# Kernel optimization log

Measured on AMD Instinct MI355X. Metric: run time of the kernel, lower is better.

Reference implementation:

```python
import math
import jax, jax.numpy as jnp
from jax import lax

D_MODEL = 2048
BATCH = 4
SEQ = 2048
DEPTH = 4
DEC_BATCH = 32
DEC_SEQ = 1

N_A_LAYERS = DEPTH // 2
N_B_LAYERS = DEPTH - N_A_LAYERS
DN_HEAD_DIM = 128
DN_QK_HEADS = D_MODEL // 128
DN_V_HEADS = 2 * DN_QK_HEADS
DN_KEY_DIM = DN_QK_HEADS * DN_HEAD_DIM
DN_VAL_DIM = DN_V_HEADS * DN_HEAD_DIM
DN_CONV_DIM = 2 * DN_KEY_DIM + DN_VAL_DIM
DN_CONV_W = 4
DN_CHUNK = 64
DN_IN_DIM = DN_CONV_DIM + DN_VAL_DIM + 2 * DN_V_HEADS
SWA_HEAD_DIM = 64
SWA_HEADS = D_MODEL // SWA_HEAD_DIM
SWA_KV_HEADS = SWA_HEADS // 8
SWA_GROUP = SWA_HEADS // SWA_KV_HEADS
SWA_Q_DIM = SWA_HEADS * SWA_HEAD_DIM
SWA_KV_DIM = SWA_KV_HEADS * SWA_HEAD_DIM
WINDOW = 128
ATTN_SCALE = SWA_HEAD_DIM ** -0.5
REL_BUCKETS = 32
REL_MAX_DIST = 128
D_FF = -(-8 * D_MODEL // (3 * 256)) * 256
EPS = 1e-6


def rms_norm(x, g):
    x32 = x.astype(jnp.float32)
    y = x32 * lax.rsqrt(jnp.mean(x32 * x32, axis=-1, keepdims=True) + EPS)
    return (y * g.astype(jnp.float32)).astype(x.dtype)


def l2_normalize(x):
    x32 = x.astype(jnp.float32)
    return x32 * lax.rsqrt(jnp.sum(x32 * x32, axis=-1, keepdims=True) + EPS)


def swiglu_ffn(h, w_gate_up, w_down):
    gate, up = jnp.split(h @ w_gate_up, 2, axis=-1)
    return (jax.nn.silu(gate) * up) @ w_down


def gated_delta_chunked(q, k, v, g, beta):
    B, L, H, dk = q.shape
    dv = v.shape[-1]
    C = DN_CHUNK
    N = L // C
    def to_chunks(t):
        return jnp.moveaxis(t.reshape((B, N, C, H) + t.shape[3:]), 3, 1)
    q, k, v, g, beta = (to_chunks(t) for t in (q, k, v, g, beta))
    gc = jnp.cumsum(g, axis=-1)
    idx = jnp.arange(C)
    incl = idx[:, None] >= idx[None, :]
    strict = idx[:, None] > idx[None, :]
    diff = gc[..., :, None] - gc[..., None, :]
    decay = jnp.where(incl, jnp.exp(jnp.where(incl, diff, 0.0)), 0.0)
    kb = k * beta[..., None]
    a_mat = jnp.where(strict, jnp.einsum('bhnid,bhnjd->bhnij', kb, k) * decay, 0.0)
    eye = jnp.eye(C, dtype=jnp.float32)
    t_mat = lax.linalg.triangular_solve(a_mat + eye, jnp.broadcast_to(eye, a_mat.shape),
                                        left_side=True, lower=True)
    u = t_mat @ (v * beta[..., None])
    w = t_mat @ (kb * jnp.exp(gc)[..., None])
    intra = jnp.einsum('bhnid,bhnjd->bhnij', q, k) * decay
    g_last = gc[..., -1]
    q_dec = q * jnp.exp(gc)[..., None]
    k_dec = k * jnp.exp(g_last[..., None] - gc)[..., None]

    def chunk_step(S, xs):
        u_n, w_n, q_n, intra_n, k_n, gl_n = xs
        v_new = u_n - w_n @ S
        o_n = q_n @ S + intra_n @ v_new
        S = S * jnp.exp(gl_n)[..., None, None] + jnp.einsum('bhcd,bhce->bhde', k_n, v_new)
        return S, o_n

    xs = tuple(jnp.moveaxis(t, 2, 0) for t in (u, w, q_dec, intra, k_dec, g_last))
    S0 = jnp.zeros((B, H, dk, dv), jnp.float32)
    S, o = lax.scan(chunk_step, S0, xs)
    o = jnp.moveaxis(o, 0, 2).reshape(B, H, L, dv).transpose(0, 2, 1, 3)
    return o, S


def gated_delta_recurrent(q, k, v, g, beta, S0):
    def token_step(S, xs):
        q_t, k_t, v_t, g_t, b_t = xs
        S = S * jnp.exp(g_t)[..., None, None]
        kv_mem = jnp.einsum('bhde,bhd->bhe', S, k_t)
        S = S + jnp.einsum('bhd,bhe->bhde', k_t, (v_t - kv_mem) * b_t[..., None])
        return S, jnp.einsum('bhde,bhd->bhe', S, q_t)
    xs = tuple(jnp.moveaxis(t, 1, 0) for t in (q, k, v, g, beta))
    S, o = lax.scan(token_step, S0, xs)
    return jnp.moveaxis(o, 0, 1), S


def deltanet_mixer(h, conv_prev, S0, w_in, conv_w, a_log, dt_bias, gnorm, w_out):
    B, L, _ = h.shape
    proj = h @ w_in
    o1 = DN_CONV_DIM
    o2 = o1 + DN_VAL_DIM
    o3 = o2 + DN_V_HEADS
    qkv_raw, z, b_raw, a_raw = proj[..., :o1], proj[..., o1:o2], proj[..., o2:o3], proj[..., o3:]
    if conv_prev is None:
        prev = jnp.zeros((B, DN_CONV_W - 1, DN_CONV_DIM), qkv_raw.dtype)
    else:
        prev = conv_prev.astype(qkv_raw.dtype)
    x_ext = jnp.concatenate([prev, qkv_raw], axis=1)
    conv = x_ext[:, 0:L] * conv_w[0]
    for j in range(1, DN_CONV_W):
        conv = conv + x_ext[:, j:j + L] * conv_w[j]
    qkv = jax.nn.silu(conv)
    rep = DN_V_HEADS // DN_QK_HEADS
    q = qkv[..., :DN_KEY_DIM].reshape(B, L, DN_QK_HEADS, DN_HEAD_DIM)
    k = qkv[..., DN_KEY_DIM:2 * DN_KEY_DIM].reshape(B, L, DN_QK_HEADS, DN_HEAD_DIM)
    v = qkv[..., 2 * DN_KEY_DIM:].reshape(B, L, DN_V_HEADS, DN_HEAD_DIM).astype(jnp.float32)
    q = jnp.repeat(l2_normalize(q) * DN_HEAD_DIM ** -0.5, rep, axis=2)
    k = jnp.repeat(l2_normalize(k), rep, axis=2)
    beta = jax.nn.sigmoid(b_raw.astype(jnp.float32))
    g = -jnp.exp(a_log.astype(jnp.float32)) * jax.nn.softplus(a_raw.astype(jnp.float32) + dt_bias.astype(jnp.float32))
    if S0 is None:
        o, S = gated_delta_chunked(q, k, v, g, beta)
    else:
        o, S = gated_delta_recurrent(q, k, v, g, beta, S0.astype(jnp.float32))
    z = z.reshape(B, L, DN_V_HEADS, DN_HEAD_DIM).astype(jnp.float32)
    o = rms_norm(o, gnorm) * jax.nn.silu(z)
    y = o.astype(h.dtype).reshape(B, L, DN_VAL_DIM) @ w_out
    return y, x_ext[:, -(DN_CONV_W - 1):], S


def t5_bucket(dist):
    d = jnp.maximum(dist, 0)
    max_exact = REL_BUCKETS // 2
    large = max_exact + (jnp.log(jnp.maximum(d, max_exact).astype(jnp.float32) / max_exact)
                         / math.log(REL_MAX_DIST / max_exact)
                         * (REL_BUCKETS - max_exact)).astype(jnp.int32)
    return jnp.where(d < max_exact, d, jnp.minimum(large, REL_BUCKETS - 1))


def sink_attention(q, k, v, dist, valid, rel_bias, sinks):
    s = jnp.einsum('...qkgd,...ckd->...kgqc', q, k, preferred_element_type=jnp.float32) * ATTN_SCALE
    bias = jnp.moveaxis(rel_bias[t5_bucket(dist)], -1, 0).reshape((SWA_KV_HEADS, SWA_GROUP) + dist.shape)
    s = jnp.where(valid, s + bias.astype(jnp.float32), -jnp.inf)
    sink = sinks.astype(jnp.float32).reshape(SWA_KV_HEADS, SWA_GROUP)[:, :, None, None]
    m = jnp.maximum(jnp.max(s, axis=-1, keepdims=True), sink)
    p = jnp.exp(s - m)
    p = p / (jnp.sum(p, axis=-1, keepdims=True) + jnp.exp(sink - m))
    return jnp.einsum('...kgqc,...ckd->...qkgd', p.astype(v.dtype), v)


def swa_prompt(q, k, v, rel_bias, sinks):
    B, L = q.shape[:2]
    nb = L // WINDOW
    qb = q.reshape(B, nb, WINDOW, SWA_KV_HEADS, SWA_GROUP, SWA_HEAD_DIM)
    pad = ((0, 0), (WINDOW, 0), (0, 0), (0, 0))
    kp = jnp.pad(k, pad).reshape(B, nb + 1, WINDOW, SWA_KV_HEADS, SWA_HEAD_DIM)
    vp = jnp.pad(v, pad).reshape(B, nb + 1, WINDOW, SWA_KV_HEADS, SWA_HEAD_DIM)
    kb = jnp.concatenate([kp[:, :-1], kp[:, 1:]], axis=2)
    vb = jnp.concatenate([vp[:, :-1], vp[:, 1:]], axis=2)
    qi = jnp.arange(WINDOW)[:, None]
    ci = jnp.arange(2 * WINDOW)[None, :]
    dist = qi + WINDOW - ci
    key_pos = jnp.arange(nb)[:, None, None] * WINDOW - WINDOW + ci
    valid = (dist >= 0) & (dist < WINDOW) & (key_pos >= 0)
    o = sink_attention(qb, kb, vb, dist, valid[:, None, None], rel_bias, sinks)
    return o.reshape(B, L, SWA_Q_DIM)


def swa_sample(q, k_all, v_all, rel_bias, sinks):
    B, T = q.shape[:2]
    Tk = k_all.shape[1]
    qi = jnp.arange(T)[:, None]
    ci = jnp.arange(Tk)[None, :]
    dist = qi + (Tk - T) - ci
    valid = (dist >= 0) & (dist < WINDOW)
    o = sink_attention(q, k_all, v_all, dist, valid, rel_bias, sinks)
    return o.reshape(B, T, SWA_Q_DIM)


def trunk(x, prompt, state_delta, state_conv, cache_k_win, cache_v_win,
          norm_mix, norm_ffn, w_in_a, conv_w_a, a_log, dt_bias, gnorm_a, w_out_a,
          norm_kv, w_kv, w_q_b, w_o_b, sinks, rel_bias, w_gate_up, w_down, norm_final):
    B, L, _ = x.shape
    new_delta, new_conv = [], []
    for i in range(N_A_LAYERS):
        h = rms_norm(x, norm_mix[i])
        y, conv_buf, S = deltanet_mixer(h, None if prompt else state_conv[i],
                                        None if prompt else state_delta[i],
                                        w_in_a[i], conv_w_a[i], a_log[i], dt_bias[i],
                                        gnorm_a[i], w_out_a[i])
        x = x + y
        x = x + swiglu_ffn(rms_norm(x, norm_ffn[i]), w_gate_up[i], w_down[i])
        new_delta.append(S)
        new_conv.append(conv_buf)
    kv = rms_norm(x, norm_kv) @ w_kv
    k_new = kv[..., :SWA_KV_DIM].reshape(B, L, SWA_KV_HEADS, SWA_HEAD_DIM)
    v_new = kv[..., SWA_KV_DIM:].reshape(B, L, SWA_KV_HEADS, SWA_HEAD_DIM)
    if prompt:
        k_all, v_all = k_new, v_new
    else:
        k_all = jnp.concatenate([cache_k_win.astype(k_new.dtype), k_new], axis=1)
        v_all = jnp.concatenate([cache_v_win.astype(v_new.dtype), v_new], axis=1)
    for j in range(N_B_LAYERS):
        i = N_A_LAYERS + j
        h = rms_norm(x, norm_mix[i])
        q = (h @ w_q_b[j]).reshape(B, L, SWA_KV_HEADS, SWA_GROUP, SWA_HEAD_DIM)
        if prompt:
            o = swa_prompt(q, k_all, v_all, rel_bias, sinks[j])
        else:
            o = swa_sample(q, k_all, v_all, rel_bias, sinks[j])
        x = x + o @ w_o_b[j]
        x = x + swiglu_ffn(rms_norm(x, norm_ffn[i]), w_gate_up[i], w_down[i])
    y = rms_norm(x, norm_final)
    return y, jnp.stack(new_delta), jnp.stack(new_conv), k_all[:, -WINDOW:], v_all[:, -WINDOW:]


def setup_inputs(seed: int = 0) -> dict:
    key = jax.random.key(seed)
    ks = jax.random.split(key, 24)
    def nrm(k, shape, scale):
        return jax.random.normal(k, shape, jnp.float32) * scale
    D = D_MODEL
    dt = jnp.exp(jax.random.uniform(ks[11], (N_A_LAYERS, DN_V_HEADS), jnp.float32,
                                    minval=math.log(1e-3), maxval=math.log(1e-1)))
    return {
        'x_prompt': nrm(ks[0], (BATCH, SEQ, D), 1.0),
        'x_sample': nrm(ks[1], (DEC_BATCH, DEC_SEQ, D), 1.0),
        'state_delta': nrm(ks[2], (N_A_LAYERS, DEC_BATCH, DN_V_HEADS, DN_HEAD_DIM, DN_HEAD_DIM), 0.05),
        'state_conv': nrm(ks[3], (N_A_LAYERS, DEC_BATCH, DN_CONV_W - 1, DN_CONV_DIM), 1.0),
        'cache_k_win': nrm(ks[4], (DEC_BATCH, WINDOW, SWA_KV_HEADS, SWA_HEAD_DIM), 1.0),
        'cache_v_win': nrm(ks[5], (DEC_BATCH, WINDOW, SWA_KV_HEADS, SWA_HEAD_DIM), 1.0),
# ... rest of the reference not shown
```

## Files before the change

kernel.hip:

```cpp
#include <hip/hip_runtime.h>
#include <cstdio>
#include <cstdint>
#include <cmath>
namespace pg8 {
#define PG8_LAS __attribute__((address_space(3)))
typedef unsigned short bf16_t;
typedef short bf16x8 __attribute__((ext_vector_type(8)));
typedef float f32x4 __attribute__((ext_vector_type(4)));
typedef unsigned u32x4 __attribute__((ext_vector_type(4)));
constexpr int BM = 256, BK = 64, HALF = 128, HTB = HALF * BK * 2  , STAGE_BYTES = 8 * HTB, NXCD = 8, WGM = 8;

__host__ __device__ __forceinline__ int lds_byte(int r, int c) { const int st = (r >> 4) * 2 + (c >> 5), rr = r & 15, cc = c & 31, ob = rr * 64 + cc * 2; return st * 1024 + (ob ^ (((ob >> 9) & 1) << 5)); }
__host__ __device__ __forceinline__ void stage_rc(int b, int& R, int& C) { const int st = b / 1024, sb = b % 1024, swz = sb ^ (((sb >> 9) & 1) << 5); R = (st >> 1) * 16 + swz / 64; C = (st & 1) * 32 + (swz % 64) / 2; }
__host__ __device__ __forceinline__ int perm32(int rho) { const int n = rho >> 4, i = rho & 15; return 8 * (i >> 2) + 4 * n + (i & 3); }

struct Unit { int pm, pn; };
struct Gemm { const bf16_t* A; const bf16_t* Bt; int M, N, K; };

struct StaticOrder {
    int nM, nN, nwg, G, c, lim;
    __host__ __device__ void init(int M, int N, int G_, int c_) { nM = M / BM; nN = N / BM; nwg = nM * nN; G = G_; c = c_; lim = nwg; }
    __host__ __device__ void map(int L, Unit& u) const {
        int wgid = L; { const int q = nwg / NXCD, r = nwg % NXCD, xcd = wgid % NXCD, off = wgid / NXCD; wgid = (xcd < r ? xcd * (q + 1) : r * (q + 1) + (xcd - r) * q) + off; }
        const int nig = WGM * nN, gid = wgid / nig, fm = gid * WGM, gsz = (nM - fm) < WGM ? (nM - fm) : WGM;
// ... 196 lines not shown

#define GAS __attribute__((address_space(1)))
#define LAS __attribute__((address_space(3)))
typedef unsigned short bf16_t;
typedef unsigned u32x4 __attribute__((ext_vector_type(4)));
typedef unsigned u32x2 __attribute__((ext_vector_type(2)));
typedef float f32x4 __attribute__((ext_vector_type(4)));
typedef float f32x16 __attribute__((ext_vector_type(16)));
typedef short bf16x8 __attribute__((ext_vector_type(8)));
typedef short bf16x4 __attribute__((ext_vector_type(4)));
#define LDS_WAIT() asm volatile("s_waitcnt lgkmcnt(0)" ::: "memory")
#define VM_WAIT() asm volatile("s_waitcnt vmcnt(0)" ::: "memory")
#define MFMA16(a, b, c) __builtin_amdgcn_mfma_f32_16x16x32_bf16((a), (b), (c), 0, 0, 0)
#define MFMA32(a, b, c) __builtin_amdgcn_mfma_f32_32x32x16_bf16((a), (b), (c), 0, 0, 0)

__device__ __forceinline__ float bf2f(bf16_t v) { return __uint_as_float((unsigned)v << 16); }
typedef float f32x2_t __attribute__((ext_vector_type(2))); typedef __bf16 bf16x2_t __attribute__((ext_vector_type(2)));
__device__ __forceinline__ unsigned pk2(float lo, float hi) { const f32x2_t v = {lo, hi}; const bf16x2_t b = __builtin_convertvector(v, bf16x2_t); return __builtin_bit_cast(unsigned, b); }
__device__ __forceinline__ bf16_t f2bf(float f) { return (bf16_t)(pk2(f, 0.f) & 0xffffu); }
__device__ __forceinline__ float fast_exp2(float x) { return __builtin_amdgcn_exp2f(x); }
__device__ __forceinline__ float fast_exp(float x) { return __builtin_amdgcn_exp2f(x * LOG2E); }
__device__ __forceinline__ float fast_rcp(float x) { return __builtin_amdgcn_rcpf(x); }
__device__ __forceinline__ float silu_f(float x) { return x * fast_rcp(1.0f + fast_exp(-x)); }
__device__ __forceinline__ float fast_rsq(float x) { return __builtin_amdgcn_rsqf(x); }
__device__ __forceinline__ float fast_log2(float x) { return __builtin_amdgcn_logf(x); }
__device__ __forceinline__ float sigmoid_f(float x) { return fast_rcp(1.0f + fast_exp(-x)); }
__device__ __forceinline__ float softplus_f(float x) { return x > 15.f ? x : fast_log2(1.0f + fast_exp(x)) * 0.6931471805599453f; }
__device__ __forceinline__ float rinv_of(float ssq) { return fast_rsq(ssq * (1.0f / D) + EPS); }
__device__ __forceinline__ float wave_sum(float v) {
#pragma unroll
    for (int o = 1; o < 64; o <<= 1) v += __shfl_xor(v, o);
    return v;
}
__device__ __forceinline__ float rinv_row4(const float* ssqp, int row, int fq) {
    const f32x4* p = (const f32x4*)(ssqp + (size_t)row * 32 + 8 * fq); const f32x4 a = p[0], b = p[1];
    float s = ((a[0] + a[1]) + (a[2] + a[3])) + ((b[0] + b[1]) + (b[2] + b[3]));
    s += __shfl_xor(s, 16); s += __shfl_xor(s, 32);
    return rinv_of(s);
}
__device__ __forceinline__ float rinv_row_full(const float* ssqp, int row) {
    const f32x4* p = (const f32x4*)(ssqp + (size_t)row * 32); float s = 0.f;
#pragma unroll
    for (int i = 0; i < 8; ++i) { const f32x4 a = p[i]; s += (a[0] + a[1]) + (a[2] + a[3]); }
    return rinv_of(s);
}
__device__ __forceinline__ int crow32(int r, int hi) { return (r & 3) + 8 * (r >> 2) + 4 * hi; }

namespace pg8 {
struct EpiProj {
    static constexpr bool PERM = true, AFTER_DRAIN = false;
    bf16_t* O; int ldc; const float* ssq; int silu_from;
    __device__ __forceinline__ void operator()(const f32x4 (&acc)[2][2][4][2], const Unit& u, int wr, int wc, int fr, int fq) const {
        asm volatile("" : "+v"(fr), "+v"(fq));
        const int row0 = u.pm * BM + wr * 64 + fr, col0 = u.pn * BM + wc * 32 + 8 * fq;
#pragma unroll
        for (int ai = 0; ai < 2; ++ai)
#pragma unroll
            for (int m = 0; m < 4; ++m) { const int row = row0 + ai * HALF + m * 16; const float ri = rinv_row4(ssq, row, fq); bf16_t* rowp = O + (size_t)row * ldc + col0;
#pragma unroll
                for (int bj = 0; bj < 2; ++bj) { f32x4 v0 = acc[ai][bj][m][0] * ri, v1 = acc[ai][bj][m][1] * ri;
                    if (u.pn >= silu_from) {
#pragma unroll
                        for (int e = 0; e < 4; ++e) { v0[e] = silu_f(v0[e]); v1[e] = silu_f(v1[e]); } }
                    u32x4 w; w.x = cvt_pk_bf16(v0[0], v0[1]); w.y = cvt_pk_bf16(v0[2], v0[3]); w.z = cvt_pk_bf16(v1[0], v1[1]); w.w = cvt_pk_bf16(v1[2], v1[3]);
                    *(u32x4*)(rowp + bj * HALF) = w; } }
    }
};
struct EpiRes {
    static constexpr bool PERM = true, AFTER_DRAIN = false;
    const float* base; float* X; bf16_t* XB; float* ssq;
    __device__ __forceinline__ void operator()(const f32x4 (&acc)[2][2][4][2], const Unit& u, int wr, int wc, int fr, int fq) const {
        asm volatile("" : "+v"(fr), "+v"(fq));
        const int row0 = u.pm * BM + wr * 64 + fr, col0 = u.pn * BM + wc * 32 + 8 * fq;
#pragma unroll
        for (int ai = 0; ai < 2; ++ai)
#pragma unroll
            for (int m = 0; m < 4; ++m) { const int row = row0 + ai * HALF + m * 16; const size_t off = (size_t)row * D + col0; float s = 0.f;
#pragma unroll
                for (int bj = 0; bj < 2; ++bj) { const f32x4 b0 = *(const f32x4*)(base + off + bj * HALF), b1 = *(const f32x4*)(base + off + bj * HALF + 4);
                    const f32x4 v0 = acc[ai][bj][m][0] + b0, v1 = acc[ai][bj][m][1] + b1;
                    *(f32x4*)(X + off + bj * HALF) = v0; *(f32x4*)(X + off + bj * HALF + 4) = v1;
                    u32x4 w; w.x = cvt_pk_bf16(v0[0], v0[1]); w.y = cvt_pk_bf16(v0[2], v0[3]); w.z = cvt_pk_bf16(v1[0], v1[1]); w.w = cvt_pk_bf16(v1[2], v1[3]);
                    *(u32x4*)(XB + off + bj * HALF) = w;
                    s += (v0[0] * v0[0] + v0[1] * v0[1]) + (v0[2] * v0[2] + v0[3] * v0[3]) + (v1[0] * v1[0] + v1[1] * v1[1]) + (v1[2] * v1[2] + v1[3] * v1[3]); }
                s += __shfl_xor(s, 16); s += __shfl_xor(s, 32);
                if (fq == 0) ssq[(size_t)row * 32 + u.pn * 4 + wc] = s; }
    }
};
template <bool HALFM> struct EpiSwigluT {
    static constexpr bool PERM = true, AFTER_DRAIN = false;
    bf16_t* O; const float* ssq;
    __device__ __forceinline__ void operator()(const f32x4 (&acc)[2][2][4][2], const Unit& u, int wr, int wc, int fr, int fq) const {
        asm volatile("" : "+v"(fr), "+v"(fq));
        const int row0 = u.pm * (HALFM ? HALF : BM) + wr * 64 + fr, col0 = u.pn * HALF + wc * 32 + 8 * fq;
#pragma unroll
        for (int ai = 0; ai < (HALFM ? 1 : 2); ++ai)
#pragma unroll
            for (int m = 0; m < 4; ++m) { const int row = row0 + ai * HALF + m * 16; const float ri = rinv_row4(ssq, row, fq); float o[8];
#pragma unroll
                for (int n = 0; n < 2; ++n)
#pragma unroll
                    for (int e = 0; e < 4; ++e) { const float g = acc[ai][0][m][n][e] * ri, up = acc[ai][1][m][n][e] * ri; o[4 * n + e] = silu_f(g) * up; }
                u32x4 w; w.x = cvt_pk_bf16(o[0], o[1]); w.y = cvt_pk_bf16(o[2], o[3]); w.z = cvt_pk_bf16(o[4], o[5]); w.w = cvt_pk_bf16(o[6], o[7]);
                *(u32x4*)(O + (size_t)row * FF + col0) = w; }
    }
};
template <bool HALFM> struct EpiQKVT {
    static constexpr bool PERM = true, AFTER_DRAIN = false;
    bf16_t* Q; bf16_t* KB; bf16_t* VT; float* kwin; float* vwin; const float* ssq;
    __device__ __forceinline__ void operator()(const f32x4 (&acc)[2][2][4][2], const Unit& u, int wr, int wc, int fr, int fq) const {
        asm volatile("" : "+v"(fr), "+v"(fq));
        const int row0 = u.pm * (HALFM ? HALF : BM) + wr * 64 + fr, cl0 = wc * 32 + 8 * fq;
#pragma unroll
        for (int ai = 0; ai < (HALFM ? 1 : 2); ++ai)
#pragma unroll
            for (int m = 0; m < 4; ++m) { const int row = row0 + ai * HALF + m * 16; const float ri = rinv_row4(ssq, row, fq); const int b = row >> 11, t = row & 2047;
#pragma unroll
                for (int bj = 0; bj < 2; ++bj) { const f32x4 v0 = acc[ai][bj][m][0] * ri, v1 = acc[ai][bj][m][1] * ri; const int cl = cl0 + bj * HALF;
// ... 44 lines not shown
typedef const float* const __attribute__((address_space(4)))* KP_T;
constexpr int CV_IN = 32 * 192, CV_BA = 32, CV_OUT = 64 * 32, CV_GU = 32 * 176, CV_DN = 88 * 32, CV_KV = 32 * 8, CV_Q = 32 * 32;
constexpr int CV_A = CV_IN + CV_BA + CV_OUT + CV_GU + CV_DN;
constexpr int CV_B0 = CV_KV + 2 * CV_Q + CV_GU + CV_DN;
constexpr int CV_B1 = 2 * CV_Q + CV_GU + CV_DN;
__host__ __device__ constexpr int cv_count(int lam) { return lam < 2 ? CV_A : (lam == 2 ? CV_B0 : CV_B1); }
__device__ __forceinline__ TrItem tr_decode(KP_T kp, unsigned char* ws, int lam, int r) {
    TrItem T; T.scale = 1.f; T.gain = nullptr;
    const float* w_gu_ = kp[20] + (size_t)lam * D * GU; const float* w_dn_ = kp[21] + (size_t)lam * FF * D;
    bf16_t* WGU = (bf16_t*)(ws + WS_WGU) + (size_t)lam * GU * D; bf16_t* WDN = (bf16_t*)(ws + WS_WDN) + (size_t)lam * D * FF;
    if (lam < 2) {
        const float* w_in_ = kp[8] + (size_t)lam * D * INDIM; const float* nm = kp[6] + lam * D;
        if (r < CV_IN) { const int kb = r / 192, nb = r % 192;
            T.src = w_in_; T.ld = INDIM; T.col0 = 64 * nb; T.K = D; T.k0 = 64 * kb; T.dst = (bf16_t*)(ws + WS_WIN) + (size_t)lam * INW * D; T.drow0 = 64 * nb; T.gain = nm; return T; } r -= CV_IN;
        if (r < CV_BA) { T.src = w_in_; T.ld = INDIM; T.col0 = INW; T.K = D; T.k0 = 64 * r; T.dst = (bf16_t*)(ws + WS_WBA) + (size_t)lam * 64 * D; T.drow0 = 0; T.gain = nm; return T; } r -= CV_BA;
        if (r < CV_OUT) { const int kb = r / 32, nb = r % 32;
            T.src = kp[13] + (size_t)lam * VALD * D; T.ld = D; T.col0 = 64 * nb; T.K = VALD; T.k0 = 64 * kb; T.dst = (bf16_t*)(ws + WS_WOUT) + (size_t)lam * D * VALD; T.drow0 = 64 * nb; return T; } r -= CV_OUT;
    } else {
        const int j = lam - 2;
        if (j == 0) { if (r < CV_KV) { const int kb = r / 8, nb = r % 8;
            T.src = kp[15]; T.ld = 512; T.col0 = 64 * nb; T.K = D; T.k0 = 64 * kb; T.dst = (bf16_t*)(ws + WS_WQKV); T.drow0 = 2048 + 64 * nb; T.gain = kp[14]; return T; } r -= CV_KV; }
        if (r < CV_Q) { const int kb = r / 32, nb = r % 32;
            T.src = kp[16] + (size_t)j * D * D; T.ld = D; T.col0 = 64 * nb; T.K = D; T.k0 = 64 * kb; T.dst = (bf16_t*)(ws + (j == 0 ? WS_WQKV : WS_WQ1)); T.drow0 = 64 * nb; T.gain = kp[6] + (2 + j) * D; T.scale = QSCALE; return T; } r -= CV_Q;
        if (r < CV_Q) { const int kb = r / 32, nb = r % 32;
            T.src = kp[17] + (size_t)j * D * D; T.ld = D; T.col0 = 64 * nb; T.K = D; T.k0 = 64 * kb; T.dst = (bf16_t*)(ws + WS_WO) + (size_t)j * D * D; T.drow0 = 64 * nb; return T; } r -= CV_Q;
    }
    if (r < CV_GU) { const int kb = r / 176, nb = r % 176; const int c = 64 * nb;
        T.src = w_gu_; T.ld = GU; T.col0 = c; T.K = D; T.k0 = 64 * kb; T.dst = WGU;
        T.drow0 = c < FF ? 256 * (c >> 7) + (c & 127) : 256 * ((c - FF) >> 7) + 128 + ((c - FF) & 127); T.gain = kp[7] + lam * D; return T; } r -= CV_GU;
    { const int kb = r / 32, nb = r % 32;
        T.src = w_dn_; T.ld = D; T.col0 = 64 * nb; T.K = FF; T.k0 = 64 * kb; T.dst = WDN; T.drow0 = 64 * nb; return T; }
}
__device__ __forceinline__ void convert_range(KP_T kp, unsigned char* ws, int lam, int first, int count, int worker, int nworkers, LAS float* scr, int lane) {
    f32x4 va[16], vb[16]; float ga[16], gb[16];
    int it = worker;
    TrItem Ta = tr_decode(kp, ws, lam, first + (it < count ? it : 0)), Tb = Ta;
    if (it < count) tr_load(Ta, va, ga, lane);
    for (; it < count; it += 2 * nworkers) {
        const bool hb = it + nworkers < count;
        if (hb) { Tb = tr_decode(kp, ws, lam, first + it + nworkers); tr_load(Tb, vb, gb, lane); }
        __builtin_amdgcn_sched_barrier(0);
        tr_store(Ta, va, ga, scr, lane);
        const bool ha = it + 2 * nworkers < count;
        if (ha) { Ta = tr_decode(kp, ws, lam, first + it + 2 * nworkers); tr_load(Ta, va, ga, lane); }
        __builtin_amdgcn_sched_barrier(0);
        if (hb) tr_store(Tb, vb, gb, scr, lane);
    }
}

__device__ __forceinline__ void row_to_bf16(const float* __restrict__ xrow, bf16_t* __restrict__ orow, float* ssq_out, int npart, int lane) {
    const f32x4* xr = (const f32x4*)xrow + lane;
    f32x4 v[8]; float s = 0.f;
#pragma unroll
    for (int j = 0; j < 8; ++j) { v[j] = xr[64 * j]; s += (v[j][0] * v[j][0] + v[j][1] * v[j][1]) + (v[j][2] * v[j][2] + v[j][3] * v[j][3]); }
    s = wave_sum(s);
    if (lane < npart) ssq_out[lane] = lane == 0 ? s : 0.f;
    u32x2* o8 = (u32x2*)orow + lane;
#pragma unroll
    for (int j = 0; j < 8; ++j) { u32x2 w; w.x = pk2(v[j][0], v[j][1]); w.y = pk2(v[j][2], v[j][3]); o8[64 * j] = w; }
}

template <bool PAIR, class F>
__device__ __forceinline__ void skinny_unit(const bf16_t* __restrict__ A, int lda, const bf16_t* __restrict__ B0, const bf16_t* __restrict__ B1, int ldb, int K,
                                            LAS float* red, int wid, int lane, int tid, F&& epi) {
    asm volatile("" : "+v"(tid), "+v"(lane));
    const int kw = K >> 3, kbeg = wid * kw;
    f32x16 acc0, acc1;
#pragma unroll
    for (int r = 0; r < 16; ++r) { acc0[r] = 0.f; acc1[r] = 0.f; }
    const bf16_t* ap = A + (size_t)(lane & 31) * lda + kbeg + 8 * (lane >> 5);
    const bf16_t* bp0 = B0 + (size_t)(lane & 31) * ldb + kbeg + 8 * (lane >> 5);
    const bf16_t* bp1 = (PAIR ? B1 : B0) + (size_t)(lane & 31) * ldb + kbeg + 8 * (lane >> 5);
    bf16x8 fa[4], fb0[4], fb1[4], ga[4], gb0[4], gb1[4];
#pragma unroll
    for (int i = 0; i < 4; ++i) { fa[i] = *(const bf16x8*)(ap + 16 * i); fb0[i] = *(const bf16x8*)(bp0 + 16 * i); if (PAIR) fb1[i] = *(const bf16x8*)(bp1 + 16 * i); }
    for (int k = 0; k < kw; k += 64) {
        const int kn = k + 64 < kw ? k + 64 : k;
#pragma unroll
        for (int i = 0; i < 4; ++i) { ga[i] = *(const bf16x8*)(ap + kn + 16 * i); gb0[i] = *(const bf16x8*)(bp0 + kn + 16 * i); if (PAIR) gb1[i] = *(const bf16x8*)(bp1 + kn + 16 * i); }
// ... 431 lines not shown
    __syncthreads();
    float kvp = 0.f;
#pragma unroll
    for (int d = 0; d < 32; ++d) { S[d] *= dec; kvp += S[d] * ks[32 * dq + d]; }
    red[dq * 128 + e] = kvp;
    __syncthreads();
    const float kv = (red[e] + red[128 + e]) + (red[256 + e] + red[384 + e]);
    const float dl = (ve - kv) * beta;
    float op = 0.f;
#pragma unroll
    for (int d = 0; d < 32; ++d) { S[d] += ks[32 * dq + d] * dl; op += S[d] * qs[32 * dq + d]; }
    __syncthreads();
    red[dq * 128 + e] = op;
#pragma unroll
    for (int d = 0; d < 32; ++d) P.Sout[sbase + (size_t)d * 128] = S[d];
    __syncthreads();
    const float o = (red[e] + red[128 + e]) + (red[256 + e] + red[384 + e]);
    if (tid < 128) { const float s = wave_sum(o * o); if ((tid & 63) == 0) wsm[tid >> 6] = s; }
    __syncthreads();
    if (tid < 128) {
        const float ri = fast_rsq((wsm[0] + wsm[1]) * (1.0f / 128.0f) + EPS);
        const float z = P.projs[(size_t)b * INDIM + 8192 + hv * 128 + e];
        P.ogs[(size_t)b * VALD + hv * 128 + e] = f2bf(o * ri * P.gnorm[e] * silu_f(z));
    }
    __syncthreads();
}

__device__ __forceinline__ int t5_bucket(int d) {
    if (d < 16) return d;
    const int v = 16 + (int)(fast_log2((float)d * 0.0625f) * (16.0f / 3.0f));
    return v < 31 ? v : 31;
}
struct AttnArgs { const bf16_t* Q; const bf16_t* KB; const bf16_t* VT; bf16_t* AO; const float* sinks; };
__device__ __forceinline__ void attn_unit(const AttnArgs& P, const LAS float* bias2, int b, int h, int qb, int lane) {
    asm volatile("" : "+v"(lane));
    const int n32 = lane & 31, hi = lane >> 5, kvh = h >> 3, q0 = 32 * qb;
    const int kt0 = q0 >= 128 ? 0 : (128 - q0) >> 5;
    const float sink2 = P.sinks[h] * LOG2E;
    bf16x8 qf[4], kf[5][4];
    const bf16_t* qp = P.Q + (size_t)(b * SEQ + q0 + n32) * D + h * 64 + 8 * hi;
#pragma unroll
    for (int s = 0; s < 4; ++s) qf[s] = *(const bf16x8*)(qp + 16 * s);
#pragma unroll
    for (int kt = 0; kt < 5; ++kt) {
        const int j0 = q0 - 128 + 32 * kt, jc = j0 >= 0 ? j0 : 0;
        const bf16_t* kp = P.KB + (size_t)(b * SEQ + jc + n32) * 256 + kvh * 64 + 8 * hi;
#pragma unroll
        for (int s = 0; s < 4; ++s) kf[kt][s] = *(const bf16x8*)(kp + 16 * s);
    }
    SCHED_FENCE();
    f32x16 st[5];
#pragma unroll
    for (int kt = 0; kt < 5; ++kt) {
#pragma unroll
        for (int r = 0; r < 16; ++r) st[kt][r] = 0.f;
#pragma unroll
        for (int s = 0; s < 4; ++s) st[kt] = MFMA32(kf[kt][s], qf[s], st[kt]);
    }
    SCHED_FENCE();
    u32x2 vlo[5][2][2], vhi[5][2][2];
#pragma unroll
    for (int kt = 0; kt < 5; ++kt) {
        const int j0 = q0 - 128 + 32 * kt, jc = j0 >= 0 ? j0 : 0;
#pragma unroll
        for (int s2 = 0; s2 < 2; ++s2)
#pragma unroll
            for (int dh = 0; dh < 2; ++dh) {
// ... 7 lines not shown
    for (int kt = 0; kt < 5; ++kt)
#pragma unroll
        for (int r = 0; r < 16; ++r) {
            const int dist = 128 - 32 * kt + n32 - crow32(r, hi);
            const bool valid = (kt >= kt0) && dist >= 0 && dist < 128;
            const float sc = valid ? st[kt][r] + bias2[h * 128 + (dist & 127)] : -INFINITY;
            st[kt][r] = sc; mx = fmaxf(mx, sc);
        }
    mx = fmaxf(mx, __shfl_xor(mx, 32));
    float l = 0.f;
#pragma unroll
    for (int kt = 0; kt < 5; ++kt)
#pragma unroll
        for (int r = 0; r < 16; ++r) { const float p = fast_exp2(st[kt][r] - mx); st[kt][r] = p; l += p; }
    l += __shfl_xor(l, 32);
    l += fast_exp2(sink2 - mx);
    const float linv = fast_rcp(l);
    f32x16 o[2];
#pragma unroll
    for (int r = 0; r < 16; ++r) { o[0][r] = 0.f; o[1][r] = 0.f; }
#pragma unroll
    for (int kt = 0; kt < 5; ++kt)
#pragma unroll
        for (int s2 = 0; s2 < 2; ++s2) {
            u32x4 w; w.x = pk2(st[kt][8 * s2 + 0], st[kt][8 * s2 + 1]); w.y = pk2(st[kt][8 * s2 + 2], st[kt][8 * s2 + 3]);
            w.z = pk2(st[kt][8 * s2 + 4], st[kt][8 * s2 + 5]); w.w = pk2(st[kt][8 * s2 + 6], st[kt][8 * s2 + 7]);
            const bf16x8 pa = __builtin_bit_cast(bf16x8, w);
#pragma unroll
            for (int dh = 0; dh < 2; ++dh) {
                u32x4 vw; vw.x = vlo[kt][s2][dh].x; vw.y = vlo[kt][s2][dh].y; vw.z = vhi[kt][s2][dh].x; vw.w = vhi[kt][s2][dh].y;
                o[dh] = MFMA32(pa, __builtin_bit_cast(bf16x8, vw), o[dh]);
            }
        }
    bf16_t* op = P.AO + (size_t)(b * SEQ + q0) * D + h * 64 + n32;
#pragma unroll
    for (int r = 0; r < 16; ++r) {
        const int m = crow32(r, hi);
        const float li = __shfl(linv, m);
        op[(size_t)m * D] = f2bf(o[0][r] * li); op[(size_t)m * D + 32] = f2bf(o[1][r] * li);
    }
}

struct SAttnArgs { const float* qs; const float* kvs; const float* ck; const float* cv; const float* sinks; bf16_t* aos; };
__device__ __forceinline__ void sattn_unit(const SAttnArgs& P, const LAS float* bias2, int b, int h, int lane) {
    const int kvh = h >> 3;
    const float qd = P.qs[(size_t)b * D + h * 64 + lane];
    const float sink2 = P.sinks[h] * LOG2E;
    float sc[2];
#pragma unroll
    for (int hh = 0; hh < 2; ++hh) {
        const int c = lane + 64 * hh + 1;
        const float* kp = (c < 128) ? P.ck + ((size_t)(b * 128 + c) * 4 + kvh) * 64 : P.kvs + (size_t)b * 512 + kvh * 64;
        float s = 0.f;
#pragma unroll
        for (int d4 = 0; d4 < 16; ++d4) { const f32x4 kv = *(const f32x4*)(kp + 4 * d4);
#pragma unroll
            for (int x = 0; x < 4; ++x) s += __uint_as_float(__builtin_amdgcn_readlane(__float_as_uint(qd), 4 * d4 + x)) * kv[x]; }
        sc[hh] = s + bias2[h * 128 + (128 - c)];
    }
    float mx = fmaxf(sc[0], sc[1]);
#pragma unroll
    for (int o = 1; o < 64; o <<= 1) mx = fmaxf(mx, __shfl_xor(mx, o));
    mx = fmaxf(mx, sink2);
    const float p0 = fast_exp2(sc[0] - mx), p1 = fast_exp2(sc[1] - mx);
    const float l = wave_sum(p0 + p1) + fast_exp2(sink2 - mx);
    float acc = 0.f;
#pragma unroll 8
    for (int cc = 0; cc < 64; ++cc) {
        const float pa = __uint_as_float(__builtin_amdgcn_readlane(__float_as_uint(p0), cc));
        const float pb = __uint_as_float(__builtin_amdgcn_readlane(__float_as_uint(p1), cc));
        const int ca = cc + 1, cb = cc + 65;
        const float* va = P.cv + ((size_t)(b * 128 + ca) * 4 + kvh) * 64;
        const float* vb = (cb < 128) ? P.cv + ((size_t)(b * 128 + cb) * 4 + kvh) * 64 : P.kvs + (size_t)b * 512 + 256 + kvh * 64;
// ... 61 lines not shown
            __builtin_amdgcn_fence(__ATOMIC_ACQUIRE, "agent");
            xb_add(&bar[XB_XGEN(bx)], 1u);
            asm volatile("s_waitcnt vmcnt(0)" ::: "memory");
        } else {
            XB_SPIN(xb_ld(&bar[XB_XGEN(bx)]) == gen, bar);
            __builtin_amdgcn_fence(__ATOMIC_ACQUIRE, "agent");
            asm volatile("s_waitcnt vmcnt(0)" ::: "memory");
        }
    }
    __syncthreads();
}

constexpr int CW_BARBASE = 131072, BAR_REGION_WORDS = 4096;
constexpr int PH_FINAL = 25, N_PHASES = 26;
#ifndef MK_EN
#define MK_EN 0xffff
#endif
#define EN(k) (((MK_EN) >> (k)) & 1)
struct Args { const float* in[23]; float* out; unsigned char* ws; int ph_lo, ph_hi, li, pad; };

constexpr size_t O_Y = 0, O_YS = 16777216, O_DP = 16842752, O_CP = 21037056, O_KP = 21233664, O_VP = 21364736, O_DS = 21495808, O_CS = 55050240, O_KS = 56623104, O_VS = 57671680;

__global__ void __launch_bounds__(NTHR, 2) mk_fwd(Args args) {
    extern __shared__ __attribute__((aligned(16))) unsigned char lds_raw[];
    LAS unsigned char* lds = (LAS unsigned char*)lds_raw;
    volatile LAS unsigned* MISC = (volatile LAS unsigned*)(lds + MISC_OFF);
    const int G = gridDim.x, bid = blockIdx.x;
    const int wid0 = __builtin_amdgcn_readfirstlane((int)threadIdx.x >> 6);
    if (threadIdx.x < 64) MISC[threadIdx.x] = 0u;
    __syncthreads();
    XcdBarrier bar = xcd_barrier_post((unsigned*)(args.ws + WS_CTL) + CW_BARBASE + args.li * BAR_REGION_WORDS, MISC + 8);
    const int lo = args.ph_lo, hi = args.ph_hi;
#define IN(k) (lo <= (k) && (k) < hi)
#define SEAM(knext) do { if (IN(knext)) xcd_barrier(bar, tid); } while (0)
#define KARG(k) (kp[(k)])
#define PH_LOCALS \
    int tid; asm volatile("v_mbcnt_lo_u32_b32 %0, -1, 0\n\tv_mbcnt_hi_u32_b32 %0, -1, %0" : "=v"(tid)); tid += wid0 * 64;     \
    const int lane = tid & 63, wid = __builtin_amdgcn_readfirstlane(tid >> 6); \
    KP_T kp = (KP_T)__builtin_amdgcn_kernarg_segment_ptr(); asm volatile("" : "+s"(kp)); \
    unsigned char* ws = (unsigned char*)KARG(24); \
    float* out = (float*)KARG(23); \
    const int gw = bid * NWAVES + wid, NGW = G * NWAVES; \
    float* ssq = (float*)(ws + WS_SSQP); float* ssqs = (float*)(ws + WS_SSQSP); \
    LAS float* red = (LAS float*)lds; \
    (void)gw; (void)NGW; (void)lane; (void)out; (void)ssq; (void)ssqs; (void)red;
#define CV_SPLIT(lam) ((lam) == 1 ? 7900 : ((lam) == 2 ? 5100 : 5200))
#define RINVS ((LAS float*)(lds + 131072))
#define BUILD_RINVS(site_ptr) do { if (tid < 32) { const float* p_ = (site_ptr) + tid * 64; float s_ = 0.f; for (int i_ = 0; i_ < 64; ++i_) s_ += p_[i_]; RINVS[tid] = rinv_of(s_); } __syncthreads(); } while (0)
#define ssq_in (ssq + (size_t)(2 * L) * MP * 32)
#define ssqs_in (ssqs + (2 * L) * SB * 64)
#define ssq_mid (ssq + (size_t)(2 * L + 1) * MP * 32)
#define ssqs_mid (ssqs + (2 * L + 1) * SB * 64)
#define ssq_out (ssq + (size_t)(2 * L + 2) * MP * 32)
#define ssqs_out (ssqs + (2 * L + 2) * SB * 64)
#define x_prompt (KARG(0))
#define x_sample (KARG(1))
#define state_delta (KARG(2))
#define state_conv (KARG(3))
#define cache_k (KARG(4))
#define cache_v (KARG(5))
#define norm_mix (KARG(6))
#define norm_ffn (KARG(7))
#define w_in (KARG(8))
#define conv_w (KARG(9))
#define a_log (KARG(10))
#define dt_bias (KARG(11))
#define gnorm (KARG(12))
// ... 11 lines not shown
#define WBA_T ((bf16_t*)(ws + WS_WBA))
#define WOUT_T ((bf16_t*)(ws + WS_WOUT))
#define WGU_T ((bf16_t*)(ws + WS_WGU))
#define WDN_T ((bf16_t*)(ws + WS_WDN))
#define WQKV_T ((bf16_t*)(ws + WS_WQKV))
#define WQ1_T ((bf16_t*)(ws + WS_WQ1))
#define WO_T ((bf16_t*)(ws + WS_WO))
#define X ((float*)(ws + WS_X))
#define XB ((bf16_t*)(ws + WS_XB))
#define PROJ ((bf16_t*)(ws + WS_PROJ))
#define BETA ((float*)(ws + WS_BETA))
#define GG ((float*)(ws + WS_G))
#define OG ((bf16_t*)(ws + WS_OG))
#define MID ((bf16_t*)(ws + WS_MID))
#define QB ((bf16_t*)(ws + WS_Q))
#define KB ((bf16_t*)(ws + WS_K))
#define VT ((bf16_t*)(ws + WS_VT))
#define AO ((bf16_t*)(ws + WS_AO))
#define XS ((float*)(ws + WS_SMP + SM_XS))
#define XSB ((bf16_t*)(ws + WS_SMP + SM_XSB))
#define PROJS ((float*)(ws + WS_SMP + SM_PROJS))
#define QKVS ((float*)(ws + WS_SMP + SM_QKVS))
#define BETAS ((float*)(ws + WS_SMP + SM_BETAS))
#define GS ((float*)(ws + WS_SMP + SM_GS))
#define OGS ((bf16_t*)(ws + WS_SMP + SM_OGS))
#define MIDS ((bf16_t*)(ws + WS_SMP + SM_MIDS))
#define QS ((float*)(ws + WS_SMP + SM_QS))
#define KVS ((float*)(ws + WS_SMP + SM_KVS))
#define AOS ((bf16_t*)(ws + WS_SMP + SM_AOS))

    if (EN(0) && IN(0)) {
        PH_LOCALS
        LAS float* scr = (LAS float*)(lds + wid * 16640);
        convert_range(kp, ws, 0, 0, cv_count(0), gw, NGW, scr, lane);
        for (int m = gw; m < MP + SB; m += NGW) {
            if (m < MP) row_to_bf16(x_prompt + (size_t)m * D, XB + (size_t)m * D, ssq + (size_t)m * 32, 32, lane);
            else row_to_bf16(x_sample + (size_t)(m - MP) * D, XSB + (size_t)(m - MP) * D, ssqs + (size_t)(m - MP) * 64, 64, lane);
        }
        for (int i = bid * NTHR + tid; i < 2 * SB * 127 * 64; i += G * NTHR) {
            const int which = i / (SB * 127 * 64), r = i % (SB * 127 * 64), b = r / (127 * 64), o = r % (127 * 64);
            const f32x4 v = *(const f32x4*)((which ? cache_v : cache_k) + (size_t)b * 128 * 256 + 256 + 4 * o);
            *(f32x4*)(out + (which ? O_VS : O_KS) + (size_t)b * 128 * 256 + 4 * o) = v;
        }
        SEAM(1);
    }

#pragma unroll 1
    for (int L = 0; L < 4; ++L) {
        const int pb = 1 + 6 * L; const bool isA = L < 2; const int j = L - 2;
        int lo = args.ph_lo, hi = args.ph_hi; asm volatile("" : "+s"(lo), "+s"(hi));
        if (IN(pb)) {
            PH_LOCALS
            if (EN(1) && isA) {
                const bf16_t* Wt = WIN_T + (size_t)L * INW * D; const bf16_t* Wba = WBA_T + (size_t)L * 64 * D;
                { pg8::Gemm g{XB, Wt, MP, INW, D}; pg8::StaticOrder S; S.init(MP, INW, G, bid);
                  pg8::EpiProj E{PROJ, INW, ssq_in, 32};
                  pg8::gemm_phase<pg8::EpiProj, pg8::StaticOrder, true, true>(lds, g, S, E, tid); }
                const float* al = a_log + L * 32; const float* dtb = dt_bias + L * 32;
                BUILD_RINVS(ssqs_in);
                for (int su = bid; su < 384 + 1 + 256; su += G) {
                    if (su < 384) {
                        skinny_unit<false>(XSB, D, Wt + (size_t)su * 32 * D, nullptr, D, D, red, wid, lane, tid,
                            [&](int m, int n, float v0, float) { PROJS[(size_t)m * INDIM + su * 32 + n] = v0 * RINVS[m]; });
                    } else if (su == 384) {
                        skinny_unit<true>(XSB, D, Wba, Wba + 32 * D, D, D, red, wid, lane, tid,
                            [&](int m, int n, float v0, float v1) { const float ri = RINVS[m]; PROJS[(size_t)m * INDIM + INW + n] = v0 * ri; PROJS[(size_t)m * INDIM + INW + 32 + n] = v1 * ri; });
                    } else {
                        const int u = su - 385;
                        skinny_unit<true>(XB + (size_t)u * 32 * D, D, Wba, Wba + 32 * D, D, D, red, wid, lane, tid,
                            [&](int m, int n, float v0, float v1) { const int row = 32 * u + m; const float ri = rinv_row_full(ssq_in, row);
                                const float braw = v0 * ri, xx = v1 * ri + dtb[n];
                                BETA[(size_t)row * 32 + n] = sigmoid_f(braw); GG[(size_t)row * 32 + n] = -fast_exp(al[n]) * softplus_f(xx); });
                    }
                }
            } else if (EN(2) && !isA) {
                const bf16_t* Wt = j == 0 ? WQKV_T : WQ1_T; const int N = j == 0 ? 2560 : 2048;
                { pg8::Gemm g{XB, Wt, MP, N, D}; pg8::StaticOrder S; S.init(MP, N, G, bid);
                  pg8::EpiQKVT<false> E{QB, KB, VT, out + O_KP, out + O_VP, ssq_in};
                  pg8::gemm_phase<pg8::EpiQKVT<false>, pg8::StaticOrder, true, true>(lds, g, S, E, tid); }
                BUILD_RINVS(ssqs_in);
                for (int su = bid; su < N / 32; su += G) {
                    skinny_unit<false>(XSB, D, Wt + (size_t)su * 32 * D, nullptr, D, D, red, wid, lane, tid,
                        [&](int m, int n, float v0, float) { const float v = v0 * RINVS[m]; const int c = su * 32 + n;
                            if (c < 2048) QS[(size_t)m * D + c] = v;
                            else { KVS[(size_t)m * 512 + (c - 2048)] = v;
                                   if (c < 2304) out[O_KS + ((size_t)m * 128 + 127) * 256 + (c - 2048)] = v; else out[O_VS + ((size_t)m * 128 + 127) * 256 + (c - 2304)] = v; } });
                }
                if (j == 0) {
                    const int nwg_ = (MP / 256) * (N / 256), rounds = (nwg_ + G - 1) / G, nidle = rounds * G - nwg_;
                    if (nidle > 0 && bid >= G - nidle) {
                        __syncthreads();
                        convert_range(kp, ws, 3, 0, CV_SPLIT(3), (bid - (G - nidle)) * NWAVES + wid, nidle * NWAVES, (LAS float*)(lds + wid * 16640), lane);
                    }
                }
            }
            SEAM(isA ? pb + 1 : pb + 2);
        }
        if (EN(3) && isA && IN(pb + 1)) {
            PH_LOCALS
            PrepArgs P{PROJ, BETA, GG, conv_w + (size_t)L * 4 * CONVD, ws + WS_PREPA, ws + WS_PREPU, (float*)(ws + WS_EGL), out + O_CP + (size_t)L * BATCH * 3 * CONVD, args.pad};
            for (int u = bid; u < BATCH * 16 * NCH; u += G) { const int n = u & 31, kh = (u >> 5) & 15, b = u >> 9; prep_unit(P, lds, b, kh, n, tid, wid, lane); }
            SConvArgs SP{PROJS, state_conv + (size_t)L * SB * 3 * CONVD, conv_w + (size_t)L * 4 * CONVD, a_log + L * 32, dt_bias + L * 32, QKVS, BETAS, GS, out + O_CS + (size_t)L * SB * 3 * CONVD};
            for (int it = gw; it < SB * 64; it += NGW) sconv_item(SP, it >> 6, it & 63, lane);
            SEAM(pb + 2);
        }
        if (IN(pb + 2)) {
            PH_LOCALS
            if (EN(4) && isA) {
                ScanArgs P{ws + WS_PREPA, ws + WS_PREPU, (const float*)(ws + WS_EGL), PROJ, gnorm + L * 128, (args.pad & 4) ? MID : OG, (args.pad & 4) ? (float*)QB : out + O_DP + (size_t)L * BATCH * 32 * 128 * 128, args.pad};
                if (!(args.pad & 1)) for (int u = bid; u < BATCH * 32; u += G) scan_unit(P, lds, u >> 5, u & 31, tid, wid, lane);
                SRecArgs R{QKVS, BETAS, GS, PROJS, gnorm + L * 128, state_delta + (size_t)L * SB * 32 * 128 * 128, out + O_DS + (size_t)L * SB * 32 * 128 * 128, OGS};
                const int base = G > 128 ? 128 : 0, nb = G > 128 ? G - 128 : G;
                if (!(args.pad & 2) && bid >= base) for (int su = bid - base; su < SB * 32; su += nb) srec_unit(R, lds, su >> 5, su & 31, tid);
                if (G > 128 && bid >= 128) {
                    __syncthreads();
                    convert_range(kp, ws, L + 1, 0, CV_SPLIT(L + 1), (bid - 128) * NWAVES + wid, (G - 128) * NWAVES, (LAS float*)(lds + wid * 16640), lane);
                }
            } else if (EN(5) && !isA) {
                LAS float* bias2 = (LAS float*)lds;
                for (int i = tid; i < 32 * 128; i += NTHR) { const int h = i >> 7, dist = i & 127; bias2[i] = rel_bias[t5_bucket(dist) * 32 + h] * LOG2E; }
                __syncthreads();
                AttnArgs P{QB, KB, VT, AO, sinks + j * 32};
                if (!(args.pad & 64)) for (int u = gw; u < BATCH * 32 * 64; u += NGW) { const int g8 = u & 7, qb = (u >> 3) & 63, kvh = (u >> 9) & 3, b = u >> 11; attn_unit(P, bias2, b, kvh * 8 + g8, qb, lane); }
                SAttnArgs SP{QS, KVS, cache_k, cache_v, sinks + j * 32, AOS};
                if (!(args.pad & 32)) for (int u = gw; u < SB * 32; u += NGW) sattn_unit(SP, bias2, u >> 5, u & 31, lane);
                __syncthreads();
            }
            SEAM(pb + 3);
        }
        if (EN(6) && IN(pb + 3)) {
            PH_LOCALS
            const bf16_t* A = isA ? OG : AO; const int K = isA ? VALD : D;
            const bf16_t* Wt = isA ? WOUT_T + (size_t)L * D * VALD : WO_T + (size_t)j * D * D;
            const float* base = L == 0 ? x_prompt : X; const float* bases = L == 0 ? x_sample : XS;
            { pg8::Gemm g{A, Wt, MP, D, K}; pg8::StaticOrder S; S.init(MP, D, G, bid);
              pg8::EpiRes E{base, X, XB, ssq_mid};
              pg8::gemm_phase<pg8::EpiRes, pg8::StaticOrder, true, true>(lds, g, S, E, tid); }
            const bf16_t* As = isA ? OGS : AOS;
            for (int su = bid; su < 64; su += G) {
                skinny_unit<false>(As, K, Wt + (size_t)su * 32 * K, nullptr, K, K, red, wid, lane, tid,
                    [&](int m, int n, float v0, float) { const size_t o = (size_t)m * D + su * 32 + n; const float v = bases[o] + v0; XS[o] = v; XSB[o] = f2bf(v);
                        float s = v * v; s += __shfl_xor(s, 1); s += __shfl_xor(s, 2); s += __shfl_xor(s, 4); s += __shfl_xor(s, 8); s += __shfl_xor(s, 16);
                        if (n == 0) ssqs_mid[m * 64 + su] = s; });
            }
            SEAM(pb + 4);
        }
        if (EN(7) && IN(pb + 4)) {
            PH_LOCALS
            const bf16_t* Wt = WGU_T + (size_t)L * GU * D;
            { pg8::Gemm g{XB, Wt, MP, GU, D}; pg8::StaticOrder S; S.init(MP, GU, G, bid);
              pg8::EpiSwigluT<false> E{MID, ssq_mid};
              pg8::gemm_phase<pg8::EpiSwigluT<false>, pg8::StaticOrder, true, true>(lds, g, S, E, tid); }
            BUILD_RINVS(ssqs_mid);
            for (int su = bid; su < FF / 32; su += G) {
                const int t = su >> 2, s4 = su & 3;
                skinny_unit<true>(XSB, D, Wt + (size_t)(256 * t + 32 * s4) * D, Wt + (size_t)(256 * t + 128 + 32 * s4) * D, D, D, red, wid, lane, tid,
                    [&](int m, int n, float v0, float v1) { const float ri = RINVS[m]; const float gt = v0 * ri, up = v1 * ri;
                        MIDS[(size_t)m * FF + su * 32 + n] = f2bf(silu_f(gt) * up); });
            }
            if (L < 3) {
                const int nwg_ = (MP / 256) * (GU / 256), rounds = (nwg_ + G - 1) / G, nidle = rounds * G - nwg_;
                if (nidle > 0 && bid >= G - nidle) {
                    __syncthreads();
                    const int f0 = CV_SPLIT(L + 1);
                    convert_range(kp, ws, L + 1, f0, cv_count(L + 1) - f0, (bid - (G - nidle)) * NWAVES + wid, nidle * NWAVES, (LAS float*)(lds + wid * 16640), lane);
                }
            }
            SEAM(pb + 5);
        }
        if (EN(8) && IN(pb + 5)) {
            PH_LOCALS
            const bf16_t* Wt = WDN_T + (size_t)L * D * FF;
            { pg8::Gemm g{MID, Wt, MP, D, FF}; pg8::StaticOrder S; S.init(MP, D, G, bid);
              const bool dm = (args.pad & 128) != 0;
              pg8::EpiRes E{X, dm ? (float*)PROJ : X, dm ? (bf16_t*)((char*)PROJ + 64 * MiB) : XB, dm ? (float*)((char*)PROJ + 100 * MiB) : ssq_out};
              pg8::gemm_phase<pg8::EpiRes, pg8::StaticOrder, true, true>(lds, g, S, E, tid); }
            for (int su = bid; su < 64; su += G) {
                skinny_unit<false>(MIDS, FF, Wt + (size_t)su * 32 * FF, nullptr, FF, FF, red, wid, lane, tid,
                    [&](int m, int n, float v0, float) { const size_t o = (size_t)m * D + su * 32 + n; const float v = XS[o] + v0; XS[o] = v; XSB[o] = f2bf(v);
                        float s = v * v; s += __shfl_xor(s, 1); s += __shfl_xor(s, 2); s += __shfl_xor(s, 4); s += __shfl_xor(s, 8); s += __shfl_xor(s, 16);
                        if (n == 0) ssqs_out[m * 64 + su] = s; });
            }
            SEAM(L == 3 ? PH_FINAL : pb + 6);
        }
    }
    if (EN(9) && IN(PH_FINAL)) {
        PH_LOCALS
        const float* sq = ssq + (size_t)8 * MP * 32; const float* sqs = ssqs + 8 * SB * 64;
        for (int m = gw; m < MP + SB; m += NGW) {
            const bool sp = m >= MP; const int r = sp ? m - MP : m;
            const float ri = rinv_of(wave_sum(sp ? sqs[r * 64 + lane] : (lane < 32 ? sq[(size_t)r * 32 + lane] : 0.f)));
            const f32x4* xr = (const f32x4*)((sp ? XS : X) + (size_t)r * D) + lane; f32x4* yr = (f32x4*)(out + (sp ? O_YS : O_Y) + (size_t)r * D) + lane; const f32x4* gr = (const f32x4*)norm_final + lane;
#pragma unroll
            for (int q = 0; q < 8; ++q) yr[64 * q] = xr[64 * q] * ri * gr[64 * q];
        }
    }
#undef IN
#undef SEAM
// ... 106 lines not shown
```

Before: 4.724 ms.

## Reschedule weight conversion ranges, use permlane reductions, LDS-broadcast attention row scales

Changes which weight-conversion ranges are done in which idle phase slots, for example converting only the input and beta/alpha parts up front and deferring others to later layers. It also simplifies convert_range by removing the double-buffered software pipeline. Cross-lane sums now use permlane16/32 swaps instead of shfl_xor, and attention reads its per-row 1/l from an LDS table instead of using shuffles. A debug flag that doubles the barriers is added as well. The rescheduled conversions risk leaving work unbalanced or missing a range, and dropping the pipeline loses load/store overlap.

```diff
diff --git a/kernel.hip b/kernel.hip
--- a/kernel.hip
+++ b/kernel.hip
@@ -252,11 +252,15 @@
     for (int o = 1; o < 64; o <<= 1) v += __shfl_xor(v, o);
     return v;
 }
+__device__ __forceinline__ float sum_fq4(float s) {
+    { const auto r = __builtin_amdgcn_permlane16_swap(__float_as_uint(s), __float_as_uint(s), false, false); s = __uint_as_float(r[0]) + __uint_as_float(r[1]); }
+    { const auto r = __builtin_amdgcn_permlane32_swap(__float_as_uint(s), __float_as_uint(s), false, false); s = __uint_as_float(r[0]) + __uint_as_float(r[1]); }
+    return s;
+}
 __device__ __forceinline__ float rinv_row4(const float* ssqp, int row, int fq) {
     const f32x4* p = (const f32x4*)(ssqp + (size_t)row * 32 + 8 * fq); const f32x4 a = p[0], b = p[1];
     float s = ((a[0] + a[1]) + (a[2] + a[3])) + ((b[0] + b[1]) + (b[2] + b[3]));
-    s += __shfl_xor(s, 16); s += __shfl_xor(s, 32);
-    return rinv_of(s);
+    return rinv_of(sum_fq4(s));
 }
 __device__ __forceinline__ float rinv_row_full(const float* ssqp, int row) {
     const f32x4* p = (const f32x4*)(ssqp + (size_t)row * 32); float s = 0.f;
@@ -303,7 +307,7 @@
                     u32x4 w; w.x = cvt_pk_bf16(v0[0], v0[1]); w.y = cvt_pk_bf16(v0[2], v0[3]); w.z = cvt_pk_bf16(v1[0], v1[1]); w.w = cvt_pk_bf16(v1[2], v1[3]);
                     *(u32x4*)(XB + off + bj * HALF) = w;
                     s += (v0[0] * v0[0] + v0[1] * v0[1]) + (v0[2] * v0[2] + v0[3] * v0[3]) + (v1[0] * v1[0] + v1[1] * v1[1]) + (v1[2] * v1[2] + v1[3] * v1[3]); }
-                s += __shfl_xor(s, 16); s += __shfl_xor(s, 32);
+                s = sum_fq4(s);
                 if (fq == 0) ssq[(size_t)row * 32 + u.pn * 4 + wc] = s; }
     }
 };
@@ -414,19 +418,11 @@
         T.src = w_dn_; T.ld = D; T.col0 = 64 * nb; T.K = FF; T.k0 = 64 * kb; T.dst = WDN; T.drow0 = 64 * nb; return T; }
 }
 __device__ __forceinline__ void convert_range(KP_T kp, unsigned char* ws, int lam, int first, int count, int worker, int nworkers, LAS float* scr, int lane) {
-    f32x4 va[16], vb[16]; float ga[16], gb[16];
-    int it = worker;
-    TrItem Ta = tr_decode(kp, ws, lam, first + (it < count ? it : 0)), Tb = Ta;
-    if (it < count) tr_load(Ta, va, ga, lane);
-    for (; it < count; it += 2 * nworkers) {
-        const bool hb = it + nworkers < count;
-        if (hb) { Tb = tr_decode(kp, ws, lam, first + it + nworkers); tr_load(Tb, vb, gb, lane); }
-        __builtin_amdgcn_sched_barrier(0);
-        tr_store(Ta, va, ga, scr, lane);
-        const bool ha = it + 2 * nworkers < count;
-        if (ha) { Ta = tr_decode(kp, ws, lam, first + it + 2 * nworkers); tr_load(Ta, va, ga, lane); }
-        __builtin_amdgcn_sched_barrier(0);
-        if (hb) tr_store(Tb, vb, gb, scr, lane);
+    for (int it = worker; it < count; it += nworkers) {
+        f32x4 va[16]; float ga[16];
+        const TrItem T = tr_decode(kp, ws, lam, first + it);
+        tr_load(T, va, ga, lane);
+        tr_store(T, va, ga, scr, lane);
     }
 }
 
@@ -924,7 +920,7 @@
     return v < 31 ? v : 31;
 }
 struct AttnArgs { const bf16_t* Q; const bf16_t* KB; const bf16_t* VT; bf16_t* AO; const float* sinks; };
-__device__ __forceinline__ void attn_unit(const AttnArgs& P, const LAS float* bias2, int b, int h, int qb, int lane) {
+__device__ __forceinline__ void attn_unit(const AttnArgs& P, const LAS float* bias2, int b, int h, int qb, int lane, int wave_id) {
     asm volatile("" : "+v"(lane));
     const int n32 = lane & 31, hi = lane >> 5, kvh = h >> 3, q0 = 32 * qb;
     const int kt0 = q0 >= 128 ? 0 : (128 - q0) >> 5;
@@ -998,13 +994,20 @@
                 o[dh] = MFMA32(pa, __builtin_bit_cast(bf16x8, vw), o[dh]);
             }
         }
+    LAS float* ltab = (LAS float*)((LAS unsigned char*)bias2 + 16384) + (__builtin_amdgcn_readfirstlane(wave_id) * 32);
+    if (hi == 0) ltab[n32] = linv;
+    LDS_WAIT();
+    f32x4 lv[4];
+#pragma unroll
+    for (int g = 0; g < 4; ++g) lv[g] = *(const LAS f32x4*)(ltab + 8 * g + 4 * hi);
     bf16_t* op = P.AO + (size_t)(b * SEQ + q0) * D + h * 64 + n32;
 #pragma unroll
     for (int r = 0; r < 16; ++r) {
         const int m = crow32(r, hi);
-        const float li = __shfl(linv, m);
+        const float li = lv[r >> 2][r & 3];
         op[(size_t)m * D] = f2bf(o[0][r] * li); op[(size_t)m * D + 32] = f2bf(o[1][r] * li);
     }
+    LDS_WAIT();
 }
 
 struct SAttnArgs { const float* qs; const float* kvs; const float* ck; const float* cv; const float* sinks; bf16_t* aos; };
@@ -1132,7 +1135,7 @@
     XcdBarrier bar = xcd_barrier_post((unsigned*)(args.ws + WS_CTL) + CW_BARBASE + args.li * BAR_REGION_WORDS, MISC + 8);
     const int lo = args.ph_lo, hi = args.ph_hi;
 #define IN(k) (lo <= (k) && (k) < hi)
-#define SEAM(knext) do { if (IN(knext)) xcd_barrier(bar, tid); } while (0)
+#define SEAM(knext) do { if (IN(knext)) { xcd_barrier(bar, tid); if (args.pad & 4096) xcd_barrier(bar, tid); } } while (0)
 #define KARG(k) (kp[(k)])
 #define PH_LOCALS \
     int tid; asm volatile("v_mbcnt_lo_u32_b32 %0, -1, 0\n\tv_mbcnt_hi_u32_b32 %0, -1, %0" : "=v"(tid)); tid += wid0 * 64;     \
@@ -1210,7 +1213,7 @@
     if (EN(0) && IN(0)) {
         PH_LOCALS
         LAS float* scr = (LAS float*)(lds + wid * 16640);
-        convert_range(kp, ws, 0, 0, cv_count(0), gw, NGW, scr, lane);
+        convert_range(kp, ws, 0, 0, CV_IN + CV_BA, gw, NGW, scr, lane);
         for (int m = gw; m < MP + SB; m += NGW) {
             if (m < MP) row_to_bf16(x_prompt + (size_t)m * D, XB + (size_t)m * D, ssq + (size_t)m * 32, 32, lane);
             else row_to_bf16(x_sample + (size_t)(m - MP) * D, XSB + (size_t)(m - MP) * D, ssqs + (size_t)(m - MP) * 64, 64, lane);
@@ -1268,7 +1271,7 @@
                     const int nwg_ = (MP / 256) * (N / 256), rounds = (nwg_ + G - 1) / G, nidle = rounds * G - nwg_;
                     if (nidle > 0 && bid >= G - nidle) {
                         __syncthreads();
-                        convert_range(kp, ws, 3, 0, CV_SPLIT(3), (bid - (G - nidle)) * NWAVES + wid, nidle * NWAVES, (LAS float*)(lds + wid * 16640), lane);
+                        convert_range(kp, ws, 2, CV_KV + CV_Q, CV_B0 - (CV_KV + CV_Q), (bid - (G - nidle)) * NWAVES + wid, nidle * NWAVES, (LAS float*)(lds + wid * 16640), lane);
                     }
                 }
             }
@@ -1292,14 +1295,14 @@
                 if (!(args.pad & 2) && bid >= base) for (int su = bid - base; su < SB * 32; su += nb) srec_unit(R, lds, su >> 5, su & 31, tid);
                 if (G > 128 && bid >= 128) {
                     __syncthreads();
-                    convert_range(kp, ws, L + 1, 0, CV_SPLIT(L + 1), (bid - 128) * NWAVES + wid, (G - 128) * NWAVES, (LAS float*)(lds + wid * 16640), lane);
+                    convert_range(kp, ws, L, CV_IN + CV_BA, CV_A - (CV_IN + CV_BA), (bid - 128) * NWAVES + wid, (G - 128) * NWAVES, (LAS float*)(lds + wid * 16640), lane);
                 }
             } else if (EN(5) && !isA) {
                 LAS float* bias2 = (LAS float*)lds;
                 for (int i = tid; i < 32 * 128; i += NTHR) { const int h = i >> 7, dist = i & 127; bias2[i] = rel_bias[t5_bucket(dist) * 32 + h] * LOG2E; }
                 __syncthreads();
                 AttnArgs P{QB, KB, VT, AO, sinks + j * 32};
-                if (!(args.pad & 64)) for (int u = gw; u < BATCH * 32 * 64; u += NGW) { const int g8 = u & 7, qb = (u >> 3) & 63, kvh = (u >> 9) & 3, b = u >> 11; attn_unit(P, bias2, b, kvh * 8 + g8, qb, lane); }
+                if (!(args.pad & 64)) for (int u = gw; u < BATCH * 32 * 64; u += NGW) { const int g8 = u & 7, qb = (u >> 3) & 63, kvh = (u >> 9) & 3, b = u >> 11; attn_unit(P, bias2, b, kvh * 8 + g8, qb, lane, wid); }
                 SAttnArgs SP{QS, KVS, cache_k, cache_v, sinks + j * 32, AOS};
                 if (!(args.pad & 32)) for (int u = gw; u < SB * 32; u += NGW) sattn_unit(SP, bias2, u >> 5, u & 31, lane);
                 __syncthreads();
@@ -1340,8 +1343,8 @@
                 const int nwg_ = (MP / 256) * (GU / 256), rounds = (nwg_ + G - 1) / G, nidle = rounds * G - nwg_;
                 if (nidle > 0 && bid >= G - nidle) {
                     __syncthreads();
-                    const int f0 = CV_SPLIT(L + 1);
-                    convert_range(kp, ws, L + 1, f0, cv_count(L + 1) - f0, (bid - (G - nidle)) * NWAVES + wid, nidle * NWAVES, (LAS float*)(lds + wid * 16640), lane);
+                    const int cnt = L == 0 ? CV_IN + CV_BA : (L == 1 ? CV_KV + CV_Q : CV_B1);
+                    convert_range(kp, ws, L + 1, 0, cnt, (bid - (G - nidle)) * NWAVES + wid, nidle * NWAVES, (LAS float*)(lds + wid * 16640), lane);
                 }
             }
             SEAM(pb + 5);
```

New measurement: 4.661 ms. About the same (-1.3%).
